# Performance work log

Measured on AMD Instinct MI355X. Metric: run time of the kernel, lower is better.

The kernel has to match this reference:

```python
"""Two-layer hybrid causal decoder trunk.

Layer 0 (even): one combined input projection split into (A) a multi-scale causal pooling mixer
(4 channel groups, trailing windows 2/4/8/16, cumulative-sum means minus the token, per-group
linear map, per-channel scale) and (B) stick-breaking attention (8 heads, sigmoid break
probabilities, log-space stick products, strictly causal, swept in 128-query blocks). Outputs are
concatenated into one output projection.
Layer 1 (odd): gated DeltaNet (8 heads, short causal conv on q/k/v, L2-normed q/k, per-head decay,
chunked delta rule, gated RMSNorm output).
Every layer: pre-RMSNorm ConvFFN (gated MLP, causal depthwise conv width 3 between up-projection and
activation), then a per-layer input embedding p[i] projected to D_MODEL, gated by a sigmoid of the
residual stream and added. Final RMSNorm.

Inputs: x (BATCH, SEQ, D_MODEL) float32, p (DEPTH, BATCH, SEQ, 256) float32, plus weights.
Output: (BATCH, SEQ, D_MODEL).
"""
import jax, jax.numpy as jnp
from jax import lax
import numpy as np

D_MODEL = 1024
BATCH = 8
SEQ = 4096
DEPTH = 2

PLE_DIM = 256
MIX_WIDTH = D_MODEL
POOL_WIDTH = MIX_WIDTH // 2
POOL_WINDOWS = (2, 4, 8, 16)
N_POOL_GROUPS = len(POOL_WINDOWS)
POOL_GROUP_DIM = POOL_WIDTH // N_POOL_GROUPS
SB_WIDTH = MIX_WIDTH - POOL_WIDTH
SB_HEAD_DIM = 64
SB_HEADS = SB_WIDTH // SB_HEAD_DIM
SB_BLOCK = 128
GDN_HEAD_DIM = 128
GDN_HEADS = MIX_WIDTH // GDN_HEAD_DIM
GDN_CONV = 4
GDN_CHUNK = 64
FFN_DIM = 2816
FFN_CONV = 3
EPS = 1e-6
N_EVEN = (DEPTH + 1) // 2
N_ODD = DEPTH // 2
EVEN_IN = POOL_WIDTH + 3 * SB_WIDTH
ODD_IN = 4 * MIX_WIDTH + 2 * GDN_HEADS


def rmsnorm(x, gain):
    xf = x.astype(jnp.float32)
    y = xf * lax.rsqrt(jnp.mean(xf * xf, axis=-1, keepdims=True) + EPS)
    return (y * gain.astype(jnp.float32)).astype(x.dtype)


def l2norm(x):
    return x * lax.rsqrt(jnp.sum(x * x, axis=-1, keepdims=True) + EPS)


def causal_dwconv(x, w):
    K = w.shape[0]
    T = x.shape[1]
    xp = jnp.pad(x, ((0, 0), (K - 1, 0), (0, 0)))
    return sum(xp[:, i:i + T] * w[i] for i in range(K))


def pool_mixer(u, pool_w, pool_scale):
    B, T, _ = u.shape
    ug = u.reshape(B, T, N_POOL_GROUPS, POOL_GROUP_DIM).astype(jnp.float32)
    cs = jnp.pad(jnp.cumsum(ug, axis=1), ((0, 0), (1, 0), (0, 0), (0, 0)))
    t = jnp.arange(T)
    win = jnp.array(POOL_WINDOWS, dtype=jnp.int32)
    start = jnp.maximum(t[:, None] + 1 - win[None, :], 0)
    g_idx = jnp.arange(N_POOL_GROUPS)[None, :]
    window_sum = cs[:, 1:] - cs[:, start, g_idx]
    count = (t[:, None] + 1 - start).astype(jnp.float32)
    y = window_sum / count[None, :, :, None] - ug
    y = jnp.einsum('btgc,gcd->btgd', y, pool_w.astype(jnp.float32))
    return (y.reshape(B, T, POOL_WIDTH) * pool_scale.astype(jnp.float32)).astype(u.dtype)


def stick_breaking_attention(q, k, v):
    T = q.shape[2]
    scale = SB_HEAD_DIM ** -0.5
    vf = v.astype(jnp.float32)
    outs = []
    for blk in range(T // SB_BLOCK):
        q0 = blk * SB_BLOCK
        end = q0 + SB_BLOCK
        z = jnp.einsum('bhqd,bhkd->bhqk', q[:, :, q0:end], k[:, :, :end]).astype(jnp.float32) * scale
        q_pos = q0 + jnp.arange(SB_BLOCK)
        k_pos = jnp.arange(end)
        valid = k_pos[None, :] < q_pos[:, None]
        log_1m = jnp.where(valid, jax.nn.log_sigmoid(-z), 0.0)
        log_keep = lax.cumsum(log_1m, axis=3, reverse=True) - log_1m
        a = jnp.where(valid, jnp.exp(jax.nn.log_sigmoid(z) + log_keep), 0.0)
        outs.append(jnp.einsum('bhqk,bhkd->bhqd', a, vf[:, :, :end]))
    return jnp.concatenate(outs, axis=2).astype(v.dtype)


def gated_delta_rule_chunked(q, k, v, g, beta):
    B, H, T, dk = q.shape
    dv = v.shape[-1]
    n = T // GDN_CHUNK
    q = q * dk ** -0.5

    def chunks(a):
        return a.reshape(B, H, n, GDN_CHUNK, *a.shape[3:])

    q, k, v, g, beta = chunks(q), chunks(k), chunks(v), chunks(g), chunks(beta)
    gc = jnp.cumsum(g, axis=-1)
    idx = jnp.arange(GDN_CHUNK)
    incl = idx[:, None] >= idx[None, :]
    strict = idx[:, None] > idx[None, :]
    decay = jnp.where(incl, jnp.exp(jnp.where(incl, gc[..., :, None] - gc[..., None, :], 0.0)), 0.0)
    k_beta = k * beta[..., None]
    a_mat = jnp.where(strict, jnp.einsum('bhncd,bhnsd->bhncs', k_beta, k) * decay, 0.0)
    rhs = jnp.concatenate([v * beta[..., None], k_beta * jnp.exp(gc)[..., None]], axis=-1)
    sol = lax.linalg.triangular_solve(jnp.eye(GDN_CHUNK, dtype=a_mat.dtype) + a_mat, rhs,
                                      left_side=True, lower=True, unit_diagonal=True)
    u, w = sol[..., :dv], sol[..., dv:]
    qk = jnp.einsum('bhncd,bhnsd->bhncs', q, k) * decay
    q_dec = q * jnp.exp(gc)[..., None]
    k_dec = k * jnp.exp(gc[..., -1:] - gc)[..., None]
    g_last = jnp.exp(gc[..., -1])
    xs = (jnp.moveaxis(qk, 2, 0), jnp.moveaxis(u, 2, 0), jnp.moveaxis(w, 2, 0),
          jnp.moveaxis(q_dec, 2, 0), jnp.moveaxis(k_dec, 2, 0), jnp.moveaxis(g_last, 2, 0))

    def step(state, inp):
        qk_c, u_c, w_c, q_c, k_c, gl = inp
        v_new = u_c - jnp.einsum('bhcd,bhde->bhce', w_c, state)
        o = jnp.einsum('bhcd,bhde->bhce', q_c, state) + jnp.einsum('bhcs,bhse->bhce', qk_c, v_new)
        state = state * gl[..., None, None] + jnp.einsum('bhcd,bhce->bhde', k_c, v_new)
        return state, o

    s0 = jnp.zeros((B, H, dk, dv), jnp.float32)
    _, o = lax.scan(step, s0, xs)
    return jnp.moveaxis(o, 0, 2).reshape(B, H, T, dv)


def even_mixer(h, w_in, pool_w, pool_scale, w_out):
    B, T, _ = h.shape
    proj = h @ w_in
    u, q, k, v = jnp.split(proj, [POOL_WIDTH, POOL_WIDTH + SB_WIDTH, POOL_WIDTH + 2 * SB_WIDTH], axis=-1)
    pool_out = pool_mixer(u, pool_w, pool_scale)

    def heads(a):
        return a.reshape(B, T, SB_HEADS, SB_HEAD_DIM).transpose(0, 2, 1, 3)

    attn = stick_breaking_attention(heads(q), heads(k), heads(v))
    attn = attn.transpose(0, 2, 1, 3).reshape(B, T, SB_WIDTH)
    return jnp.concatenate([pool_out, attn], axis=-1) @ w_out


def odd_mixer(h, w_in, conv_w, a_log, dt_bias, norm_w, w_out):
    B, T, _ = h.shape
    proj = h @ w_in
    qkv, z, b, a = jnp.split(proj, [3 * MIX_WIDTH, 4 * MIX_WIDTH, 4 * MIX_WIDTH + GDN_HEADS], axis=-1)
    qkv = jax.nn.silu(causal_dwconv(qkv, conv_w))
    q, k, v = jnp.split(qkv, 3, axis=-1)

    def heads(x_):
        return x_.reshape(B, T, GDN_HEADS, GDN_HEAD_DIM).transpose(0, 2, 1, 3).astype(jnp.float32)

    q, k, v = l2norm(heads(q)), l2norm(heads(k)), heads(v)
    beta = jax.nn.sigmoid(b.astype(jnp.float32)).transpose(0, 2, 1)
    g = (-jnp.exp(a_log.astype(jnp.float32))
         * jax.nn.softplus(a.astype(jnp.float32) + dt_bias.astype(jnp.float32))).transpose(0, 2, 1)
    o = gated_delta_rule_chunked(q, k, v, g, beta).transpose(0, 2, 1, 3)
    o = o * lax.rsqrt(jnp.mean(o * o, axis=-1, keepdims=True) + EPS) * norm_w.astype(jnp.float32)
    o = o * jax.nn.silu(z.reshape(B, T, GDN_HEADS, GDN_HEAD_DIM).astype(jnp.float32))
    return o.reshape(B, T, MIX_WIDTH).astype(h.dtype) @ w_out


def conv_ffn(h, w_up, conv_w, w_down):
    up = causal_dwconv(h @ w_up, conv_w)
    gate, val = jnp.split(up, 2, axis=-1)
    return (jax.nn.silu(gate) * val) @ w_down


def setup_inputs(seed: int = 0) -> dict:
    key = jax.random.key(seed)
    ks = jax.random.split(key, 24)
    f32 = jnp.float32

    def dense(k_, shape, fan_in):
        return jax.random.normal(k_, shape, f32) * fan_in ** -0.5

    def gain(k_, shape):
        return 1.0 + 0.02 * jax.random.normal(k_, shape, f32)

    dt = jnp.exp(jax.random.uniform(ks[11], (N_ODD, GDN_HEADS), f32, np.log(1e-3), np.log(1e-1)))
    return {
        'x': jax.random.normal(ks[0], (BATCH, SEQ, D_MODEL), f32),
        'p': jax.random.normal(ks[1], (DEPTH, BATCH, SEQ, PLE_DIM), f32),
        'mix_norm_e': gain(ks[2], (N_EVEN, D_MODEL)),
        'w_in_e': dense(ks[3], (N_EVEN, D_MODEL, EVEN_IN), D_MODEL),
        'pool_w': dense(ks[4], (N_EVEN, N_POOL_GROUPS, POOL_GROUP_DIM, POOL_GROUP_DIM), POOL_GROUP_DIM),
        'pool_scale': 1.0 + 0.1 * jax.random.normal(ks[5], (N_EVEN, POOL_WIDTH), f32),
        'w_out_e': dense(ks[6], (N_EVEN, MIX_WIDTH, D_MODEL), MIX_WIDTH),
        'mix_norm_o': gain(ks[7], (N_ODD, D_MODEL)),
        'w_in_o': dense(ks[8], (N_ODD, D_MODEL, ODD_IN), D_MODEL),
        'conv_qkv_o': dense(ks[9], (N_ODD, GDN_CONV, 3 * MIX_WIDTH), GDN_CONV),
        'a_log_o': jnp.log(jax.random.uniform(ks[10], (N_ODD, GDN_HEADS), f32, 1.0, 16.0)),
        'dt_bias_o': dt + jnp.log(-jnp.expm1(-dt)),
        'gdn_norm_o': gain(ks[12], (N_ODD, GDN_HEAD_DIM)),
        'w_out_o': dense(ks[13], (N_ODD, MIX_WIDTH, D_MODEL), MIX_WIDTH),
        'ffn_norm': gain(ks[14], (DEPTH, D_MODEL)),
        'w_up': dense(ks[15], (DEPTH, D_MODEL, 2 * FFN_DIM), D_MODEL),
        'ffn_conv': dense(ks[16], (DEPTH, FFN_CONV, 2 * FFN_DIM), FFN_CONV),
        'w_down': dense(ks[17], (DEPTH, FFN_DIM, D_MODEL), FFN_DIM),
        'ple_norm': gain(ks[18], (DEPTH, D_MODEL)),
        'w_ple_gate': dense(ks[19], (DEPTH, D_MODEL, D_MODEL), D_MODEL),
        'w_ple': dense(ks[20], (DEPTH, PLE_DIM, D_MODEL), PLE_DIM),
        'final_norm': gain(ks[21], (D_MODEL,)),
    }


def reference(x, p, mix_norm_e, w_in_e, pool_w, pool_scale, w_out_e,
              mix_norm_o, w_in_o, conv_qkv_o, a_log_o, dt_bias_o, gdn_norm_o, w_out_o,
              ffn_norm, w_up, ffn_conv, w_down, ple_norm, w_ple_gate, w_ple, final_norm):
    for i in range(DEPTH):
        j = i // 2
        if i % 2 == 0:
            x = x + even_mixer(rmsnorm(x, mix_norm_e[j]), w_in_e[j], pool_w[j], pool_scale[j], w_out_e[j])
        else:
            x = x + odd_mixer(rmsnorm(x, mix_norm_o[j]), w_in_o[j], conv_qkv_o[j], a_log_o[j],
                              dt_bias_o[j], gdn_norm_o[j], w_out_o[j])
        x = x + conv_ffn(rmsnorm(x, ffn_norm[i]), w_up[i], ffn_conv[i], w_down[i])
        gate = jax.nn.sigmoid(rmsnorm(x, ple_norm[i]) @ w_ple_gate[i])
        x = x + (p[i] @ w_ple[i]) * gate
    return rmsnorm(x, final_norm)
```

## Files before the change

kernel.hip:

```cpp
#include <hip/hip_runtime.h>
#include <hip/hip_cooperative_groups.h>
#include <stdint.h>
#include <cstdio>
namespace cg = cooperative_groups;

#ifndef REP_PHASE
#define REP_PHASE -1
#endif
#ifndef MULTI_LAUNCH
#define MULTI_LAUNCH 0
#endif

#define DI __device__ __forceinline__
typedef unsigned short bf16_t;
typedef short bf16x8 __attribute__((ext_vector_type(8)));
typedef float f32x4 __attribute__((ext_vector_type(4)));
typedef float f32x2 __attribute__((ext_vector_type(2)));
typedef float f32x16 __attribute__((ext_vector_type(16)));
typedef unsigned u32x4 __attribute__((ext_vector_type(4)));
typedef unsigned u32x2 __attribute__((ext_vector_type(2)));
typedef __bf16 hbf2 __attribute__((ext_vector_type(2)));

DI unsigned pk2(float lo, float hi) { f32x2 v = {lo, hi}; hbf2 r = __builtin_convertvector(v, hbf2); return __builtin_bit_cast(unsigned, r); }
DI bf16_t f2bf(float x) { return (bf16_t)(pk2(x, 0.f) & 0xffffu); }
// ... 121 lines not shown
      for (int n = 0; n < 8; ++n) acc[m][n] = mfma16(bfr[n], af[m], acc[m][n]);
    __builtin_amdgcn_s_setprio(0);
    st = (st == 2) ? 0 : st + 1;
  }
  __syncthreads();
}

DI int permrow(int r) { const int s = r & 31; return (r & ~31) | (((s >> 2) & 3) << 3) | ((s >> 4) << 2) | (s & 3); }
DI void tile_decode(int i, int MT, int NT, int& mt, int& nt) {
  const int g = i / (64 * NT); const int il = i - g * 64 * NT; int gm = MT - 64 * g; gm = gm < 64 ? gm : 64;
  nt = il / gm; mt = 64 * g + (il - nt * gm);
}

DI void transpose_convert(const float* __restrict__ W, int ldw, int K, int mode, int coloff, const float* __restrict__ gain,
                          bf16_t* __restrict__ dst, int kt, int ntile, float* tile, int tid) {
  const int n0 = ntile * 64;
  const int tx = tid & 63, ty = tid >> 6;
  const int n = n0 + tx;
  int src; bool valid = true;
  if (mode == 0) { src = coloff + n; }
  else if (mode == 1) { const int j = n >> 8, nl = n & 255, wc = nl >> 7, hp = (nl >> 6) & 1, nt4 = (nl & 63) >> 4, fr = nl & 15; const int ch = 128 * j + 64 * wc + 32 * hp + 16 * (nt4 & 1) + fr; src = (nt4 < 2) ? ch : 2816 + ch; }
  else { if (n < 3072) src = n; else if (n < 3088) src = 4096 + (n - 3072); else { src = 0; valid = false; } }
  __syncthreads();
#pragma unroll 4
  for (int i = 0; i < 16; ++i) {
    const int kl = ty + 4 * i, k = 64 * kt + kl;
    float v = 0.f;
    if (valid) { v = W[(size_t)k * ldw + src]; if (gain) v *= gain[k]; }
    tile[kl * 65 + tx] = v;
  }
  __syncthreads();
  const int nl = tid >> 2, kc = tid & 3;
#pragma unroll
  for (int cc = 0; cc < 2; ++cc) {
    const int kch = kc * 2 + cc;
    float v[8];
#pragma unroll
    for (int i = 0; i < 8; ++i) v[i] = tile[(8 * kch + i) * 65 + nl];
    u32x4 o = {pk2(v[0], v[1]), pk2(v[2], v[3]), pk2(v[4], v[5]), pk2(v[6], v[7])};
    *(u32x4*)(dst + (size_t)(n0 + nl) * K + 64 * kt + 8 * kch) = o;
  }
}

DI void phase_prologue(const P& p, unsigned char* smem, int tid) {
  float* tile = (float*)smem;
  bf16_t* wsb = (bf16_t*)p.ws;
  for (int task = 0; task < 17; ++task) {
    const float* W; int ldw, K, Nd, mode = 0, coloff = 0; const float* gain = nullptr; size_t doff;
    switch (task) {
      case 0: W = p.in[3]; ldw = 2048; K = 1024; Nd = 2048; gain = p.in[2]; doff = OFF_WT_INE; break;
      case 1: W = p.in[6]; ldw = 1024; K = 1024; Nd = 1024; doff = OFF_WT_OUTE; break;
      case 2: W = p.in[8]; ldw = 4112; K = 1024; Nd = 3328; mode = 2; gain = p.in[7]; doff = OFF_WT_INO; break;
      case 3: W = p.in[8]; ldw = 4112; K = 1024; Nd = 1024; coloff = 3072; gain = p.in[7]; doff = OFF_WT_Z; break;
      case 4: W = p.in[13]; ldw = 1024; K = 1024; Nd = 1024; doff = OFF_WT_OUTO; break;
      case 5: W = p.in[15]; ldw = 5632; K = 1024; Nd = 5632; mode = 1; gain = p.in[14]; doff = OFF_WT_UP; break;
      case 6: W = p.in[15] + 1024ull * 5632; ldw = 5632; K = 1024; Nd = 5632; mode = 1; gain = p.in[14] + 1024; doff = OFF_WT_UP + 5632ull * 1024 * 2; break;
      case 7: W = p.in[17]; ldw = 1024; K = 2816; Nd = 1024; doff = OFF_WT_DOWN; break;
      case 8: W = p.in[17] + 2816ull * 1024; ldw = 1024; K = 2816; Nd = 1024; doff = OFF_WT_DOWN + 1024ull * 2816 * 2; break;
      case 9: W = p.in[19]; ldw = 1024; K = 1024; Nd = 1024; gain = p.in[18]; doff = OFF_WT_PLEG; break;
      case 10: W = p.in[19] + 1024ull * 1024; ldw = 1024; K = 1024; Nd = 1024; gain = p.in[18] + 1024; doff = OFF_WT_PLEG + 1024ull * 1024 * 2; break;
      case 11: W = p.in[20]; ldw = 1024; K = 256; Nd = 1024; doff = OFF_WT_PLE; break;
      case 12: W = p.in[20] + 256ull * 1024; ldw = 1024; K = 256; Nd = 1024; doff = OFF_WT_PLE + 1024ull * 256 * 2; break;
      default: W = p.in[4] + (size_t)(task - 13) * 128 * 128; ldw = 128; K = 128; Nd = 128; doff = OFF_WT_POOL + (size_t)(task - 13) * 128 * 128 * 2; break;
    }
    const int nkt = K / 64, ntl = nkt * (Nd / 64);
    for (int t = blockIdx.x; t < ntl; t += gridDim.x)
      transpose_convert(W, ldw, K, mode, coloff, gain, (bf16_t*)(p.ws + doff), t % nkt, t / nkt, tile, tid);
  }
  {
    const float* x = p.in[0]; bf16_t* xb = (bf16_t*)(p.ws + OFF_XB); float* ss = (float*)(p.ws + OFF_SS);
    const int lane = tid & 63, wid = tid >> 6;
    for (int row = blockIdx.x * 4 + wid; row < NTOK; row += gridDim.x * 4) {
      float s = 0.f;
#pragma unroll
      for (int i = 0; i < 4; ++i) {
        const f32x4 v = *(const f32x4*)(x + (size_t)row * 1024 + 256 * i + 4 * lane);
        s += v.x * v.x + v.y * v.y + v.z * v.z + v.w * v.w;
        u32x2 o = {pk2(v.x, v.y), pk2(v.z, v.w)};
        *(u32x2*)(xb + (size_t)row * 1024 + 256 * i + 4 * lane) = o;
      }
#pragma unroll
      for (int off = 32; off > 0; off >>= 1) s += __shfl_xor(s, off);
      if (lane == 0) ss[row] = s;
    }
    for (int i = blockIdx.x * 256 + tid; i < 6 * NTOK; i += gridDim.x * 256) ss[NTOK + i] = 0.f;
    const float* pp = p.in[1]; bf16_t* pb = (bf16_t*)(p.ws + OFF_PB);
    const size_t n4 = 2ull * 32768 * 256 / 4;
    for (size_t i = (size_t)blockIdx.x * 256 + tid; i < n4; i += (size_t)gridDim.x * 256) {
      const f32x4 v = *(const f32x4*)(pp + 4 * i);
      u32x2 o = {pk2(v.x, v.y), pk2(v.z, v.w)};
// ... 234 lines not shown
    }
  }
}

DI void phase_z_gate(const P& p, unsigned char* smem, int tid) {
  GEMM_IDS
  const bf16_t* xb = (const bf16_t*)(p.ws + OFF_XB); const bf16_t* wt = (const bf16_t*)(p.ws + OFF_WT_Z);
  const float* ssc = (const float*)(p.ws + OFF_SS) + 3 * NTOK;
  const bf16_t* ob_in = (const bf16_t*)(p.ws + OFF_UT);
  bf16_t* ob = (bf16_t*)(p.ws + OFF_OB);
  const float* nw = p.in[12];
  for (int i = blockIdx.x; i < 256 * 4; i += gridDim.x) {
    int mt, nt; tile_decode(i, 256, 4, mt, nt);
    const int m0 = mt * 128, n0 = nt * 256;
    const bf16_t* pa = xb + (size_t)(m0 + lrow) * 1024;
    f32x4 acc[4][8]; zero_acc8(acc);
    gemm_core(acc, pa, pa + 64 * 1024, wt + (size_t)(n0 + permrow(lrow)) * 1024, 64 * 1024, 32, smem, tid);
    EPI_IDS
    const int hd = 2 * nt + wc;
#pragma unroll
    for (int m = 0; m < 4; ++m) {
      const int row = m0 + 64 * wr + 16 * m + fr;
      const int chunk = ((row >> 12) * 8 + hd) * 64 + ((row & 4095) >> 6);
      const bf16_t* op = ob_in + (size_t)chunk * 8192 + (row & 63);
      float s = 0.f;
      {
        const bf16_t* oq = op + (size_t)(8 * fq) * 64;
#pragma unroll 1
        for (int q = 0; q < 4; ++q) {
#pragma unroll
          for (int j = 0; j < 8; ++j) { const float o = bf2f(oq[j * 64]); s += o * o; }
          oq += 32 * 64;
        }
      }
      s += __shfl_xor(s, 16); s += __shfl_xor(s, 32);
      const float on = rsqrtf(s * (1.f / 128.f) + EPSF);
      const float rs = rsqrtf(ssc[row] * (1.f / 1024.f) + EPSF);
      __builtin_amdgcn_sched_barrier(0);
#pragma unroll
      for (int q = 0; q < 4; ++q) {
        const int cl = 32 * q + 8 * fq;
        const f32x4 z0 = acc[m][2 * q] * rs, z1 = acc[m][2 * q + 1] * rs;
        const f32x4 w0 = *(const f32x4*)(nw + cl), w1 = *(const f32x4*)(nw + cl + 4);
        float r[8];
#pragma unroll
        for (int j = 0; j < 4; ++j) {
          r[j] = bf2f(op[(size_t)(cl + j) * 64]) * on * w0[j] * siluf_(z0[j]);
          r[4 + j] = bf2f(op[(size_t)(cl + 4 + j) * 64]) * on * w1[j] * siluf_(z1[j]);
        }
        u32x4 o = {pk2(r[0], r[1]), pk2(r[2], r[3]), pk2(r[4], r[5]), pk2(r[6], r[7])};
        *(u32x4*)(ob + (size_t)row * 1024 + n0 + 128 * wc + cl) = o;
      }
      __builtin_amdgcn_sched_barrier(0);
    }
  }
}

#ifndef DUMMY_MODE
#define DUMMY_MODE -1
#endif
DI void phase_dummy(const P& p, int mode, unsigned char* smem, int tid) {
  GEMM_IDS
  const bf16_t* xb = (const bf16_t*)(p.ws + OFF_XB);
  const bf16_t* wg = (const bf16_t*)(p.ws + OFF_WT_PLEG);
  for (int i = blockIdx.x; i < 256 * 4; i += gridDim.x) {
    int mt, nt; tile_decode(i, 256, 4, mt, nt);
    if (mode == 1) { mt = 0; nt = 0; }
    if (mode == 2) { mt = blockIdx.x & 255; nt = 0; }
    const int m0 = mt * 128, n0 = nt * 256;
    const bf16_t* pa = xb + (size_t)(m0 + lrow) * 1024;
    f32x4 acc[4][8]; zero_acc8(acc);
    gemm_core(acc, pa, pa + 64 * 1024, wg + (size_t)(n0 + lrow) * 1024, 64 * 1024, 32, smem, tid);
// ... 44 lines not shown
    *(u32x2*)(sV + vst + i * 4352) = (u32x2){rv[i].x, rv[i].y}; *(u32x2*)(sV + vst + i * 4352 + 8) = (u32x2){rv[i].z, rv[i].w};
  }
  __syncthreads();
  int cur = 0;
  for (; kt >= 0; --kt) {
    if (kt > 0) {
#pragma unroll
      for (int i = 0; i < 2; ++i) { rk[i] = *(const u32x4*)(kbase + (size_t)((kt - 1) * 64 + 32 * i) * 1536); rv[i] = *(const u32x4*)(vbase + (size_t)(32 * i) * 4096 + (kt - 1) * 64); }
    }
    const unsigned char* cK = sK + cur * 8192; const unsigned char* cV = sV + cur * 8704;
    const int s0 = kt * 64;
#pragma unroll
    for (int sub = 1; sub >= 0; --sub) {
      const int ks = s0 + 32 * sub;
      if (ks <= qw) {
        f32x16 sc;
#pragma unroll
        for (int i = 0; i < 16; ++i) sc[i] = 0.f;
#pragma unroll
        for (int s = 0; s < 4; ++s) {
          const bf16x8 kf = *(const bf16x8*)(cK + (32 * sub + r) * 128 + (((2 * s + hh) ^ (r & 7)) << 4));
          sc = mfma32(kf, qf[s], sc);
        }
        const bool diag = (ks == qw);
        float lm[16], ls[16];
#pragma unroll
        for (int i = 0; i < 16; ++i) {
          const float z = sc[i];
          const float e = fexp2(-fabsf(z));
          const float sp = fmaxf(z, 0.f) + flog2(1.f + e);
          const bool valid = !diag || (crow(i, hh) < r);
          lm[i] = valid ? -sp : 0.f;
          ls[i] = valid ? (z - sp) : -1e30f;
        }
        float G[4], Pp[4], Tt[4];
#pragma unroll
        for (int g = 0; g < 4; ++g) { G[g] = (lm[4 * g] + lm[4 * g + 1]) + (lm[4 * g + 2] + lm[4 * g + 3]); Pp[g] = __shfl_xor(G[g], 32); Tt[g] = G[g] + Pp[g]; }
        float after = carry;
        f32x16 av;
#pragma unroll
        for (int g = 3; g >= 0; --g) {
          float base = after + (hh == 0 ? Pp[g] : 0.f);
          float k3 = base, k2 = k3 + lm[4 * g + 3], k1 = k2 + lm[4 * g + 2], k0 = k1 + lm[4 * g + 1];
          av[4 * g + 3] = fexp2(ls[4 * g + 3] + k3); av[4 * g + 2] = fexp2(ls[4 * g + 2] + k2);
          av[4 * g + 1] = fexp2(ls[4 * g + 1] + k1); av[4 * g + 0] = fexp2(ls[4 * g + 0] + k0);
          after += Tt[g];
        }
        carry = after;
#pragma unroll
        for (int s = 0; s < 2; ++s) {
          const bf16x8 ap = pack_step(av, s);
#pragma unroll
          for (int dt = 0; dt < 2; ++dt) {
            const unsigned char* vp = cV + (32 * dt + r) * 136 + (32 * sub + 16 * s + 4 * hh) * 2;
            const bf16x8 vf = mk8(*(const u32x2*)vp, *(const u32x2*)(vp + 16));
            oacc[dt] = mfma32(vf, ap, oacc[dt]);
          }
        }
      }
    }
    if (kt > 0) {
      unsigned char* nK = sK + (cur ^ 1) * 8192; unsigned char* nV = sV + (cur ^ 1) * 8704;
#pragma unroll
      for (int i = 0; i < 2; ++i) {
        *(u32x4*)(nK + kst + i * 4096) = rk[i];
        *(u32x2*)(nV + vst + i * 4352) = (u32x2){rv[i].x, rv[i].y}; *(u32x2*)(nV + vst + i * 4352 + 8) = (u32x2){rv[i].z, rv[i].w};
      }
    }
// ... 70 lines not shown
  static DI void run(float (&sol)[64], const float* A_v) {
    float s = sol[I];
#pragma unroll
    for (int g8 = 0; g8 < (I + 31) / 32; ++g8) {
      f32x4 a[8];
#pragma unroll
      for (int q = 0; q < 8; ++q) if (32 * g8 + 4 * q < I) a[q] = *(const f32x4*)(A_v + I * 68 + 32 * g8 + 4 * q);
#pragma unroll
      for (int q = 0; q < 8; ++q) {
        const int j = 32 * g8 + 4 * q;
        if (j + 0 < I) s -= a[q].x * sol[j + 0];
        if (j + 1 < I) s -= a[q].y * sol[j + 1];
        if (j + 2 < I) s -= a[q].z * sol[j + 2];
        if (j + 3 < I) s -= a[q].w * sol[j + 3];
      }
      __builtin_amdgcn_sched_barrier(0);
    }
    sol[I] = s;
    SolveRow<I + 1>::run(sol, A_v);
  }
};
template <> struct SolveRow<64> { static DI void run(float (&)[64], const float*) {} };

constexpr int GD_RAW = 0, GD_Q = 18224, GD_K = GD_Q + 17408, GD_V = GD_K + 17408, GD_GC = GD_V + 17408, GD_BETA = GD_GC + 256;
DI void gdn_chunk_item(const P& p, int qi, int item, unsigned char* smem, int tid) {
  const int lane = tid & 63, w = tid >> 6, r = lane & 31, hh = lane >> 5;
  const int h = item & 7, n = (item >> 3) & 63, bq = item >> 9;
  const int b = 2 * qi + bq;
  const int chunk = (b * 8 + h) * 64 + n;
  const bf16_t* qkv = (const bf16_t*)(p.ws + OFF_QKV) + (size_t)(bq * 4096) * 3072;
  const float* gb = (const float*)(p.ws + OFF_GB);
  const float* cw = p.in[9];
  float* gc_s = (float*)(smem + GD_GC); float* beta_s = (float*)(smem + GD_BETA);
  __syncthreads();
  if (w == 0) {
    const int tok = b * 4096 + 64 * n + lane;
    float g = gb[(size_t)tok * 16 + 8 + h]; const float be = gb[(size_t)tok * 16 + h];
#pragma unroll
    for (int off = 1; off < 64; off <<= 1) { const float t = __shfl_up(g, off); if (lane >= off) g += t; }
    gc_s[lane] = g; beta_s[lane] = be;
  }
#pragma unroll 1
  for (int pp = 0; pp < 3; ++pp) {
    for (int i = 0; i < 5; ++i) {
      const int idx = tid + 256 * i;
      if (idx < 1072) {
        const int rr = idx >> 4, c = idx & 15; const int t = 64 * n - 3 + rr;
        u32x4 v = {0u, 0u, 0u, 0u};
        if (t >= 0) v = *(const u32x4*)(qkv + (size_t)t * 3072 + pp * 1024 + h * 128 + 8 * c);
        *(u32x4*)(smem + GD_RAW + rr * 272 + 16 * c) = v;
      }
    }
    __syncthreads();
    {
      const int row = tid >> 2, qtr = tid & 3; const int ch0 = 32 * qtr;
      float y[32];
#pragma unroll
      for (int sub = 0; sub < 4; ++sub) {
        float a[8];
#pragma unroll
        for (int e = 0; e < 8; ++e) a[e] = 0.f;
#pragma unroll
        for (int tap = 0; tap < 4; ++tap) {
          const u32x4 xv = *(const u32x4*)(smem + GD_RAW + (row + tap) * 272 + (ch0 + 8 * sub) * 2);
          const float* wp = cw + (size_t)tap * 3072 + pp * 1024 + h * 128 + ch0 + 8 * sub;
          const f32x4 w0 = *(const f32x4*)wp, w1 = *(const f32x4*)(wp + 4);
          a[0] += w0.x * bflo(xv.x); a[1] += w0.y * bfhi(xv.x); a[2] += w0.z * bflo(xv.y); a[3] += w0.w * bfhi(xv.y);
          a[4] += w1.x * bflo(xv.z); a[5] += w1.y * bfhi(xv.z); a[6] += w1.z * bflo(xv.w); a[7] += w1.w * bfhi(xv.w);
        }
#pragma unroll
        for (int e = 0; e < 8; ++e) y[8 * sub + e] = siluf_(a[e]);
        __builtin_amdgcn_sched_barrier(0);
      }
      if (pp < 2) {
        float s = 0.f;
#pragma unroll
        for (int e = 0; e < 32; ++e) s += y[e] * y[e];
        s += __shfl_xor(s, 1); s += __shfl_xor(s, 2);
        const float inv = rsqrtf(s + EPSF) * (pp == 0 ? 0.08838834764831845f : 1.f);
#pragma unroll
        for (int e = 0; e < 32; ++e) y[e] *= inv;
      }
      unsigned char* dst = smem + (pp == 0 ? GD_Q : pp == 1 ? GD_K : GD_V) + row * 272 + ch0 * 2;
#pragma unroll
      for (int sub = 0; sub < 4; ++sub) {
        u32x4 o = {pk2(y[8 * sub], y[8 * sub + 1]), pk2(y[8 * sub + 2], y[8 * sub + 3]), pk2(y[8 * sub + 4], y[8 * sub + 5]), pk2(y[8 * sub + 6], y[8 * sub + 7])};
        *(u32x4*)(dst + 16 * sub) = o;
      }
// ... 64 lines not shown
      for (int c8 = 0; c8 < 8; ++c8) {
        float kv[8];
#pragma unroll
        for (int e = 0; e < 8; ++e) kv[e] = bf2f(*(const bf16_t*)(smem + GD_K + (8 * c8 + e) * 272 + d * 2)) * __expf(gl - gc_v[8 * c8 + e]);
        u32x4 o = {pk2(kv[0], kv[1]), pk2(kv[2], kv[3]), pk2(kv[4], kv[5]), pk2(kv[6], kv[7])};
        *(u32x4*)(kd + 8 * c8) = o;
      }
    }
    if (tid == 0) ((float*)(p.ws + OFF_GL))[chunk] = __expf(gc_s[63]);
    __syncthreads();
    {
      bf16_t* wn = (bf16_t*)(p.ws + OFF_WN) + (size_t)chunk * 8192;
      bf16_t* qd = (bf16_t*)(p.ws + OFF_QD) + (size_t)chunk * 8192;
#pragma unroll 1
      for (int i = 0; i < 4; ++i) {
        const int idx = tid + 256 * i; const int lo = (idx >> 4) * 272 + (idx & 15) * 16;
        *(u32x4*)(wn + (size_t)idx * 8) = *(const u32x4*)(smem + GD_V + lo);
        *(u32x4*)(qd + (size_t)idx * 8) = *(const u32x4*)(smem + GD_Q + lo);
      }
    }
  }
}

constexpr int SC_W = 0, SC_QD = 17408, SC_QK = 34816, SC_KD = 34816 + 9216;
DI bf16x8 pack44(const f32x4& a, const f32x4& b) { u32x4 v = {pk2(a.x, a.y), pk2(a.z, a.w), pk2(b.x, b.y), pk2(b.z, b.w)}; return __builtin_bit_cast(bf16x8, v); }
DI void scan_item(const P& p, int item, unsigned char* smem, int tid) {
  const int lane = tid & 63, w = tid >> 6, fr = lane & 15, fq = lane >> 4;
  const int bh = item >> 1, e0 = 64 * (item & 1) + 16 * w;
  const bf16_t* WN = (const bf16_t*)(p.ws + OFF_WN); const bf16_t* QD = (const bf16_t*)(p.ws + OFF_QD);
  const bf16_t* KD = (const bf16_t*)(p.ws + OFF_KD); const bf16_t* QK = (const bf16_t*)(p.ws + OFF_QK);
  const bf16_t* UT = (const bf16_t*)(p.ws + OFF_UT); const float* GL = (const float*)(p.ws + OFF_GL);
  f32x4 S[8];
#pragma unroll
  for (int dt = 0; dt < 8; ++dt) S[dt] = (f32x4){0.f, 0.f, 0.f, 0.f};
  u32x4 st[14];
  const int chunk0 = bh * 64;
#define SC_LOAD(CH) do { \
    const size_t cb = (size_t)(CH) * 8192; \
    _Pragma("unroll") for (int i = 0; i < 4; ++i) { st[i] = *(const u32x4*)(WN + cb + (size_t)(tid + 256 * i) * 8); st[4 + i] = *(const u32x4*)(QD + cb + (size_t)(tid + 256 * i) * 8); st[10 + i] = *(const u32x4*)(KD + cb + (size_t)(tid + 256 * i) * 8); } \
    _Pragma("unroll") for (int i = 0; i < 2; ++i) st[8 + i] = *(const u32x4*)(QK + (size_t)(CH) * 4096 + (size_t)(tid + 256 * i) * 8); \
  } while (0)
#define SC_STORE() do { \
    _Pragma("unroll") for (int i = 0; i < 4; ++i) { const int idx = tid + 256 * i; const int o16 = (idx >> 4) * 272 + (idx & 15) * 16; *(u32x4*)(smem + SC_W + o16) = st[i]; *(u32x4*)(smem + SC_QD + o16) = st[4 + i]; \
      const int o8 = (idx >> 3) * 144 + (idx & 7) * 16; *(u32x4*)(smem + SC_KD + o8) = st[10 + i]; } \
    _Pragma("unroll") for (int i = 0; i < 2; ++i) { const int idx = tid + 256 * i; const int o8 = (idx >> 3) * 144 + (idx & 7) * 16; *(u32x4*)(smem + SC_QK + o8) = st[8 + i]; } \
  } while (0)
  SC_LOAD(chunk0);
  __syncthreads();
  for (int n = 0; n < 64; ++n) {
    const int chunk = chunk0 + n;
    SC_STORE();
    __syncthreads();
    if (n + 1 < 64) SC_LOAD(chunk + 1);
    f32x4 vn[4];
    {
      const bf16_t* up = UT + (size_t)chunk * 8192 + (size_t)(e0 + fr) * 64 + 4 * fq;
#pragma unroll
      for (int ct = 0; ct < 4; ++ct) { const u32x2 u = *(const u32x2*)(up + 16 * ct); vn[ct] = (f32x4){bflo(u.x), bfhi(u.x), bflo(u.y), bfhi(u.y)}; }
    }
    const float gl = GL[chunk];
    bf16x8 Sp[4];
#pragma unroll
    for (int kk = 0; kk < 4; ++kk) Sp[kk] = pack44(S[2 * kk], S[2 * kk + 1]);
#pragma unroll
    for (int ct = 0; ct < 4; ++ct)
#pragma unroll
      for (int kk = 0; kk < 4; ++kk) {
        const unsigned char* ap = smem + SC_W + (16 * ct + fr) * 272 + (32 * kk + 4 * fq) * 2;
        vn[ct] = mfma16(mk8(*(const u32x2*)ap, *(const u32x2*)(ap + 32)), Sp[kk], vn[ct]);
      }
    bf16x8 vp[2];
    vp[0] = pack44(vn[0], vn[1]); vp[1] = pack44(vn[2], vn[3]);
#pragma unroll
    for (int ct = 0; ct < 4; ++ct) {
      f32x4 o = {0.f, 0.f, 0.f, 0.f};
#pragma unroll
      for (int kk = 0; kk < 4; ++kk) {
        const unsigned char* ap = smem + SC_QD + (16 * ct + fr) * 272 + (32 * kk + 4 * fq) * 2;
        o = mfma16(mk8(*(const u32x2*)ap, *(const u32x2*)(ap + 32)), Sp[kk], o);
      }
#pragma unroll
      for (int kc = 0; kc < 2; ++kc) {
        const unsigned char* ap = smem + SC_QK + (16 * ct + fr) * 144 + (32 * kc + 4 * fq) * 2;
        o = mfma16(mk8(*(const u32x2*)ap, *(const u32x2*)(ap + 32)), vp[kc], o);
      }
      bf16_t* op = (bf16_t*)(p.ws + OFF_UT) + (size_t)chunk * 8192 + (size_t)(e0 + fr) * 64 + 16 * ct + 4 * fq;
      *(u32x2*)op = (u32x2){pk2(o.x, o.y), pk2(o.z, o.w)};
    }
#pragma unroll
    for (int dt = 0; dt < 8; ++dt) {
      S[dt] = S[dt] * gl;
#pragma unroll
      for (int kc = 0; kc < 2; ++kc) {
        const unsigned char* ap = smem + SC_KD + (16 * dt + fr) * 144 + (32 * kc + 4 * fq) * 2;
        S[dt] = mfma16(mk8(*(const u32x2*)ap, *(const u32x2*)(ap + 32)), vp[kc], S[dt]);
      }
    }
    __syncthreads();
  }
}

DI void phase_final(const P& p, int tid) {
  const int lane = tid & 63, wid = tid >> 6;
  float* x = p.out; const float* g = p.in[21];
  for (int row = blockIdx.x * 4 + wid; row < NTOK; row += gridDim.x * 4) {
    f32x4 v[4]; float s = 0.f;
#pragma unroll
    for (int i = 0; i < 4; ++i) { v[i] = *(const f32x4*)(x + (size_t)row * 1024 + 256 * i + 4 * lane); s += v[i].x * v[i].x + v[i].y * v[i].y + v[i].z * v[i].z + v[i].w * v[i].w; }
#pragma unroll
    for (int off = 32; off > 0; off >>= 1) s += __shfl_xor(s, off);
// ... 22 lines not shown
DI XcdBarrier xcd_barrier_post(unsigned* bar, volatile LAS unsigned* st) {
  XcdBarrier b; b.bar = bar; b.x = xb_xcc_id(); b.st = st;
  if (threadIdx.x == 0) (void)xb_add(&bar[XB_XCNT(b.x)], 1u);
  return b;
}
DI void xcd_barrier_complete(unsigned* bar, unsigned x, unsigned& nloc, unsigned& nx) {
  const unsigned G = gridDim.x * gridDim.y * gridDim.z;
  unsigned sum, cnt, mine, sp = 0u;
  for (;;) {
    sum = 0u; cnt = 0u; mine = 0u;
#pragma unroll
    for (unsigned j = 0; j < 16; ++j) { const unsigned c = xb_ld(&bar[XB_XCNT(j)]); sum += c; cnt += (c > 0u) ? 1u : 0u; mine = (j == x) ? c : mine; }
    if (sum == G) break;
    __builtin_amdgcn_s_sleep(1);
    if ((++sp & 255u) == 0u) { if (xb_ld(&bar[XB_TMO])) break; if (sp > XB_SPIN_CAP) { atomicAdd(&bar[XB_TMO], 1u); break; } }
  }
  nloc = mine > 0u ? mine : 1u; nx = cnt > 0u ? cnt : 1u;
}
DI void xcd_barrier(const XcdBarrier& b) {
  asm volatile("s_waitcnt vmcnt(0)" ::: "memory");
  __syncthreads();
  if (threadIdx.x == 0) {
    unsigned* bar = b.bar;
    asm volatile("" : "+s"(bar));
    __builtin_amdgcn_s_waitcnt(0);
    unsigned nloc = b.st[0], nx = b.st[1];
    if (nloc == 0u) { xcd_barrier_complete(bar, b.x, nloc, nx); b.st[0] = nloc; b.st[1] = nx; }
    const unsigned old = xb_add(&bar[XB_XSUB(b.x)], 1u);
    const unsigned gen = old / nloc;
    if (old + 1u == (gen + 1u) * nloc) {
      __builtin_amdgcn_fence(__ATOMIC_RELEASE, "agent");
      asm volatile("s_waitcnt vmcnt(0)" ::: "memory");
      const unsigned og = xb_add(&bar[XB_TOP], 1u);
      const unsigned tg = og / nx;
      if (og + 1u == (tg + 1u) * nx) xb_add(&bar[XB_TOPGEN], 1u);
      else XB_SPIN(xb_ld(&bar[XB_TOPGEN]) == tg, bar);
      __builtin_amdgcn_fence(__ATOMIC_ACQUIRE, "agent");
      xb_add(&bar[XB_XGEN(b.x)], 1u);
      asm volatile("s_waitcnt vmcnt(0)" ::: "memory");
    } else {
      XB_SPIN(xb_ld(&bar[XB_XGEN(b.x)]) == gen, bar);
      __builtin_amdgcn_fence(__ATOMIC_ACQUIRE, "agent");
      asm volatile("s_waitcnt vmcnt(0)" ::: "memory");
    }
  }
  __syncthreads();
}

constexpr int N_PHASES = 24;
typedef const __attribute__((address_space(4))) P* KP;
DI P loadP(KP kp) {
  P p;
#pragma unroll
  for (int i = 0; i < 22; ++i) p.in[i] = kp->in[i];
  p.out = kp->out; p.ws = kp->ws;
  return p;
}
#define SSP(k) ((float*)(p.ws + OFF_SS) + (k) * NTOK)
#define PH_BEGIN { KP kp = (KP)__builtin_amdgcn_kernarg_segment_ptr(); asm volatile("" : "+s"(kp)); \
    unsigned zz_; asm volatile("v_mov_b32 %0, 0" : "=v"(zz_)); \
    int tid = wbase + (int)__builtin_amdgcn_mbcnt_hi(~0u, __builtin_amdgcn_mbcnt_lo(~0u, zz_)); asm volatile("" : "+v"(tid)); \
    const P p = loadP(kp);
#define PH_END } xcd_barrier(xb);

// ... 86 lines not shown
```

Baseline: 4.734 ms.

## Flatten prologue tasks, transpose UT layout, stage conv weights and simplify stick-breaking math

The weight-conversion prologue now iterates over one flat tile index spanning all 17 tasks, so blocks stay busy instead of idling at the tail of each task. The scan stores its output transposed so the gated-RMSNorm epilogue reads it with vector loads, and the scan prefetches its UT chunk into shared memory with the other operands. The GDN conv weights are staged in LDS, and the stick-breaking softplus is rewritten with the causal mask applied only on the diagonal block. The barrier pins the XCD index in a scalar register. The scan now writes scalar bf16 values with strided addresses, which may cost some write efficiency.

New measurement: 4.464 ms. -5.7%, faster.

```diff
diff --git a/kernel.hip b/kernel.hip
--- a/kernel.hip
+++ b/kernel.hip
@@ -167,7 +167,7 @@
   else if (mode == 1) { const int j = n >> 8, nl = n & 255, wc = nl >> 7, hp = (nl >> 6) & 1, nt4 = (nl & 63) >> 4, fr = nl & 15; const int ch = 128 * j + 64 * wc + 32 * hp + 16 * (nt4 & 1) + fr; src = (nt4 < 2) ? ch : 2816 + ch; }
   else { if (n < 3072) src = n; else if (n < 3088) src = 4096 + (n - 3072); else { src = 0; valid = false; } }
   __syncthreads();
-#pragma unroll 4
+#pragma unroll
   for (int i = 0; i < 16; ++i) {
     const int kl = ty + 4 * i, k = 64 * kt + kl;
     float v = 0.f;
@@ -190,27 +190,32 @@
 DI void phase_prologue(const P& p, unsigned char* smem, int tid) {
   float* tile = (float*)smem;
   bf16_t* wsb = (bf16_t*)p.ws;
-  for (int task = 0; task < 17; ++task) {
-    const float* W; int ldw, K, Nd, mode = 0, coloff = 0; const float* gain = nullptr; size_t doff;
+  for (int g = blockIdx.x; g < 6992; g += gridDim.x) {
+    int task, base;
+    if (g < 512) { task = 0; base = 0; } else if (g < 768) { task = 1; base = 512; } else if (g < 1600) { task = 2; base = 768; }
+    else if (g < 1856) { task = 3; base = 1600; } else if (g < 2112) { task = 4; base = 1856; } else if (g < 3520) { task = 5; base = 2112; }
+    else if (g < 4928) { task = 6; base = 3520; } else if (g < 5632) { task = 7; base = 4928; } else if (g < 6336) { task = 8; base = 5632; }
+    else if (g < 6592) { task = 9; base = 6336; } else if (g < 6848) { task = 10; base = 6592; } else if (g < 6912) { task = 11; base = 6848; }
+    else if (g < 6976) { task = 12; base = 6912; } else { task = 13 + ((g - 6976) >> 2); base = 6976 + 4 * (task - 13); }
+    const float* W; int ldw, K, mode = 0, coloff = 0; const float* gain = nullptr; size_t doff;
     switch (task) {
-      case 0: W = p.in[3]; ldw = 2048; K = 1024; Nd = 2048; gain = p.in[2]; doff = OFF_WT_INE; break;
-      case 1: W = p.in[6]; ldw = 1024; K = 1024; Nd = 1024; doff = OFF_WT_OUTE; break;
-      case 2: W = p.in[8]; ldw = 4112; K = 1024; Nd = 3328; mode = 2; gain = p.in[7]; doff = OFF_WT_INO; break;
-      case 3: W = p.in[8]; ldw = 4112; K = 1024; Nd = 1024; coloff = 3072; gain = p.in[7]; doff = OFF_WT_Z; break;
-      case 4: W = p.in[13]; ldw = 1024; K = 1024; Nd = 1024; doff = OFF_WT_OUTO; break;
-      case 5: W = p.in[15]; ldw = 5632; K = 1024; Nd = 5632; mode = 1; gain = p.in[14]; doff = OFF_WT_UP; break;
-      case 6: W = p.in[15] + 1024ull * 5632; ldw = 5632; K = 1024; Nd = 5632; mode = 1; gain = p.in[14] + 1024; doff = OFF_WT_UP + 5632ull * 1024 * 2; break;
-      case 7: W = p.in[17]; ldw = 1024; K = 2816; Nd = 1024; doff = OFF_WT_DOWN; break;
-      case 8: W = p.in[17] + 2816ull * 1024; ldw = 1024; K = 2816; Nd = 1024; doff = OFF_WT_DOWN + 1024ull * 2816 * 2; break;
-      case 9: W = p.in[19]; ldw = 1024; K = 1024; Nd = 1024; gain = p.in[18]; doff = OFF_WT_PLEG; break;
-      case 10: W = p.in[19] + 1024ull * 1024; ldw = 1024; K = 1024; Nd = 1024; gain = p.in[18] + 1024; doff = OFF_WT_PLEG + 1024ull * 1024 * 2; break;
-      case 11: W = p.in[20]; ldw = 1024; K = 256; Nd = 1024; doff = OFF_WT_PLE; break;
-      case 12: W = p.in[20] + 256ull * 1024; ldw = 1024; K = 256; Nd = 1024; doff = OFF_WT_PLE + 1024ull * 256 * 2; break;
-      default: W = p.in[4] + (size_t)(task - 13) * 128 * 128; ldw = 128; K = 128; Nd = 128; doff = OFF_WT_POOL + (size_t)(task - 13) * 128 * 128 * 2; break;
-    }
-    const int nkt = K / 64, ntl = nkt * (Nd / 64);
-    for (int t = blockIdx.x; t < ntl; t += gridDim.x)
-      transpose_convert(W, ldw, K, mode, coloff, gain, (bf16_t*)(p.ws + doff), t % nkt, t / nkt, tile, tid);
+      case 0: W = p.in[3]; ldw = 2048; K = 1024; gain = p.in[2]; doff = OFF_WT_INE; break;
+      case 1: W = p.in[6]; ldw = 1024; K = 1024; doff = OFF_WT_OUTE; break;
+      case 2: W = p.in[8]; ldw = 4112; K = 1024; mode = 2; gain = p.in[7]; doff = OFF_WT_INO; break;
+      case 3: W = p.in[8]; ldw = 4112; K = 1024; coloff = 3072; gain = p.in[7]; doff = OFF_WT_Z; break;
+      case 4: W = p.in[13]; ldw = 1024; K = 1024; doff = OFF_WT_OUTO; break;
+      case 5: W = p.in[15]; ldw = 5632; K = 1024; mode = 1; gain = p.in[14]; doff = OFF_WT_UP; break;
+      case 6: W = p.in[15] + 1024ull * 5632; ldw = 5632; K = 1024; mode = 1; gain = p.in[14] + 1024; doff = OFF_WT_UP + 5632ull * 1024 * 2; break;
+      case 7: W = p.in[17]; ldw = 1024; K = 2816; doff = OFF_WT_DOWN; break;
+      case 8: W = p.in[17] + 2816ull * 1024; ldw = 1024; K = 2816; doff = OFF_WT_DOWN + 1024ull * 2816 * 2; break;
+      case 9: W = p.in[19]; ldw = 1024; K = 1024; gain = p.in[18]; doff = OFF_WT_PLEG; break;
+      case 10: W = p.in[19] + 1024ull * 1024; ldw = 1024; K = 1024; gain = p.in[18] + 1024; doff = OFF_WT_PLEG + 1024ull * 1024 * 2; break;
+      case 11: W = p.in[20]; ldw = 1024; K = 256; doff = OFF_WT_PLE; break;
+      case 12: W = p.in[20] + 256ull * 1024; ldw = 1024; K = 256; doff = OFF_WT_PLE + 1024ull * 256 * 2; break;
+      default: W = p.in[4] + (size_t)(task - 13) * 128 * 128; ldw = 128; K = 128; doff = OFF_WT_POOL + (size_t)(task - 13) * 128 * 128 * 2; break;
+    }
+    const int nkt = K / 64; const int t = g - base;
+    transpose_convert(W, ldw, K, mode, coloff, gain, (bf16_t*)(p.ws + doff), t % nkt, t / nkt, tile, tid);
   }
   {
     const float* x = p.in[0]; bf16_t* xb = (bf16_t*)(p.ws + OFF_XB); float* ss = (float*)(p.ws + OFF_SS);
@@ -491,32 +496,27 @@
     for (int m = 0; m < 4; ++m) {
       const int row = m0 + 64 * wr + 16 * m + fr;
       const int chunk = ((row >> 12) * 8 + hd) * 64 + ((row & 4095) >> 6);
-      const bf16_t* op = ob_in + (size_t)chunk * 8192 + (row & 63);
+      const bf16_t* op = ob_in + (size_t)chunk * 8192 + (row & 63) * 64 + 8 * fq;
+      u32x4 ov[4];
       float s = 0.f;
-      {
-        const bf16_t* oq = op + (size_t)(8 * fq) * 64;
-#pragma unroll 1
-        for (int q = 0; q < 4; ++q) {
-#pragma unroll
-          for (int j = 0; j < 8; ++j) { const float o = bf2f(oq[j * 64]); s += o * o; }
-          oq += 32 * 64;
-        }
+#pragma unroll
+      for (int q = 0; q < 4; ++q) {
+        ov[q] = *(const u32x4*)(op + (q >> 1) * 4096 + 32 * (q & 1));
+        const float a0 = bflo(ov[q].x), a1 = bfhi(ov[q].x), a2 = bflo(ov[q].y), a3 = bfhi(ov[q].y), a4 = bflo(ov[q].z), a5 = bfhi(ov[q].z), a6 = bflo(ov[q].w), a7 = bfhi(ov[q].w);
+        s += a0 * a0 + a1 * a1 + a2 * a2 + a3 * a3 + a4 * a4 + a5 * a5 + a6 * a6 + a7 * a7;
       }
       s += __shfl_xor(s, 16); s += __shfl_xor(s, 32);
       const float on = rsqrtf(s * (1.f / 128.f) + EPSF);
       const float rs = rsqrtf(ssc[row] * (1.f / 1024.f) + EPSF);
-      __builtin_amdgcn_sched_barrier(0);
 #pragma unroll
       for (int q = 0; q < 4; ++q) {
         const int cl = 32 * q + 8 * fq;
         const f32x4 z0 = acc[m][2 * q] * rs, z1 = acc[m][2 * q + 1] * rs;
         const f32x4 w0 = *(const f32x4*)(nw + cl), w1 = *(const f32x4*)(nw + cl + 4);
+        const f32x4 o0 = {bflo(ov[q].x), bfhi(ov[q].x), bflo(ov[q].y), bfhi(ov[q].y)}, o1 = {bflo(ov[q].z), bfhi(ov[q].z), bflo(ov[q].w), bfhi(ov[q].w)};
         float r[8];
 #pragma unroll
-        for (int j = 0; j < 4; ++j) {
-          r[j] = bf2f(op[(size_t)(cl + j) * 64]) * on * w0[j] * siluf_(z0[j]);
-          r[4 + j] = bf2f(op[(size_t)(cl + 4 + j) * 64]) * on * w1[j] * siluf_(z1[j]);
-        }
+        for (int j = 0; j < 4; ++j) { r[j] = o0[j] * on * w0[j] * siluf_(z0[j]); r[4 + j] = o1[j] * on * w1[j] * siluf_(z1[j]); }
         u32x4 o = {pk2(r[0], r[1]), pk2(r[2], r[3]), pk2(r[4], r[5]), pk2(r[6], r[7])};
         *(u32x4*)(ob + (size_t)row * 1024 + n0 + 128 * wc + cl) = o;
       }
@@ -607,28 +607,28 @@
           const bf16x8 kf = *(const bf16x8*)(cK + (32 * sub + r) * 128 + (((2 * s + hh) ^ (r & 7)) << 4));
           sc = mfma32(kf, qf[s], sc);
         }
-        const bool diag = (ks == qw);
-        float lm[16], ls[16];
+        float sp[16], ls[16];
 #pragma unroll
         for (int i = 0; i < 16; ++i) {
           const float z = sc[i];
-          const float e = fexp2(-fabsf(z));
-          const float sp = fmaxf(z, 0.f) + flog2(1.f + e);
-          const bool valid = !diag || (crow(i, hh) < r);
-          lm[i] = valid ? -sp : 0.f;
-          ls[i] = valid ? (z - sp) : -1e30f;
+          sp[i] = flog2(1.f + fexp2(z));
+          ls[i] = z - sp[i];
+        }
+        if (ks == qw) {
+#pragma unroll
+          for (int i = 0; i < 16; ++i) { const bool valid = crow(i, hh) < r; sp[i] = valid ? sp[i] : 0.f; ls[i] = valid ? ls[i] : -1e30f; }
         }
         float G[4], Pp[4], Tt[4];
 #pragma unroll
-        for (int g = 0; g < 4; ++g) { G[g] = (lm[4 * g] + lm[4 * g + 1]) + (lm[4 * g + 2] + lm[4 * g + 3]); Pp[g] = __shfl_xor(G[g], 32); Tt[g] = G[g] + Pp[g]; }
+        for (int g = 0; g < 4; ++g) { G[g] = (sp[4 * g] + sp[4 * g + 1]) + (sp[4 * g + 2] + sp[4 * g + 3]); Pp[g] = __shfl_xor(G[g], 32); Tt[g] = G[g] + Pp[g]; }
         float after = carry;
         f32x16 av;
 #pragma unroll
         for (int g = 3; g >= 0; --g) {
           float base = after + (hh == 0 ? Pp[g] : 0.f);
-          float k3 = base, k2 = k3 + lm[4 * g + 3], k1 = k2 + lm[4 * g + 2], k0 = k1 + lm[4 * g + 1];
-          av[4 * g + 3] = fexp2(ls[4 * g + 3] + k3); av[4 * g + 2] = fexp2(ls[4 * g + 2] + k2);
-          av[4 * g + 1] = fexp2(ls[4 * g + 1] + k1); av[4 * g + 0] = fexp2(ls[4 * g + 0] + k0);
+          float k3 = base, k2 = k3 + sp[4 * g + 3], k1 = k2 + sp[4 * g + 2], k0 = k1 + sp[4 * g + 1];
+          av[4 * g + 3] = fexp2(ls[4 * g + 3] - k3); av[4 * g + 2] = fexp2(ls[4 * g + 2] - k2);
+          av[4 * g + 1] = fexp2(ls[4 * g + 1] - k1); av[4 * g + 0] = fexp2(ls[4 * g + 0] - k0);
           after += Tt[g];
         }
         carry = after;
@@ -745,7 +745,7 @@
 };
 template <> struct SolveRow<64> { static DI void run(float (&)[64], const float*) {} };
 
-constexpr int GD_RAW = 0, GD_Q = 18224, GD_K = GD_Q + 17408, GD_V = GD_K + 17408, GD_GC = GD_V + 17408, GD_BETA = GD_GC + 256;
+constexpr int GD_RAW = 0, GD_Q = 18224, GD_K = GD_Q + 17408, GD_V = GD_K + 17408, GD_GC = GD_V + 17408, GD_BETA = GD_GC + 256, GD_CW = GD_BETA + 256;
 DI void gdn_chunk_item(const P& p, int qi, int item, unsigned char* smem, int tid) {
   const int lane = tid & 63, w = tid >> 6, r = lane & 31, hh = lane >> 5;
   const int h = item & 7, n = (item >> 3) & 63, bq = item >> 9;
@@ -774,6 +774,8 @@
         *(u32x4*)(smem + GD_RAW + rr * 272 + 16 * c) = v;
       }
     }
+#pragma unroll
+    for (int i = 0; i < 2; ++i) { const int idx = tid + 256 * i; ((float*)(smem + GD_CW))[idx] = cw[(size_t)(idx >> 7) * 3072 + pp * 1024 + h * 128 + (idx & 127)]; }
     __syncthreads();
     {
       const int row = tid >> 2, qtr = tid & 3; const int ch0 = 32 * qtr;
@@ -786,7 +788,7 @@
 #pragma unroll
         for (int tap = 0; tap < 4; ++tap) {
           const u32x4 xv = *(const u32x4*)(smem + GD_RAW + (row + tap) * 272 + (ch0 + 8 * sub) * 2);
-          const float* wp = cw + (size_t)tap * 3072 + pp * 1024 + h * 128 + ch0 + 8 * sub;
+          const float* wp = (const float*)(smem + GD_CW) + tap * 128 + ch0 + 8 * sub;
           const f32x4 w0 = *(const f32x4*)wp, w1 = *(const f32x4*)(wp + 4);
           a[0] += w0.x * bflo(xv.x); a[1] += w0.y * bfhi(xv.x); a[2] += w0.z * bflo(xv.y); a[3] += w0.w * bfhi(xv.y);
           a[4] += w1.x * bflo(xv.z); a[5] += w1.y * bfhi(xv.z); a[6] += w1.z * bflo(xv.w); a[7] += w1.w * bfhi(xv.w);
@@ -897,28 +899,28 @@
   }
 }
 
-constexpr int SC_W = 0, SC_QD = 17408, SC_QK = 34816, SC_KD = 34816 + 9216;
+constexpr int SC_W = 0, SC_QD = 17408, SC_QK = 34816, SC_KD = 34816 + 9216, SC_U = 34816 + 9216 + 18432;
 DI bf16x8 pack44(const f32x4& a, const f32x4& b) { u32x4 v = {pk2(a.x, a.y), pk2(a.z, a.w), pk2(b.x, b.y), pk2(b.z, b.w)}; return __builtin_bit_cast(bf16x8, v); }
 DI void scan_item(const P& p, int item, unsigned char* smem, int tid) {
   const int lane = tid & 63, w = tid >> 6, fr = lane & 15, fq = lane >> 4;
-  const int bh = item >> 1, e0 = 64 * (item & 1) + 16 * w;
+  const int bh = item >> 1, hf = item & 1;
   const bf16_t* WN = (const bf16_t*)(p.ws + OFF_WN); const bf16_t* QD = (const bf16_t*)(p.ws + OFF_QD);
   const bf16_t* KD = (const bf16_t*)(p.ws + OFF_KD); const bf16_t* QK = (const bf16_t*)(p.ws + OFF_QK);
-  const bf16_t* UT = (const bf16_t*)(p.ws + OFF_UT); const float* GL = (const float*)(p.ws + OFF_GL);
+  bf16_t* UT = (bf16_t*)(p.ws + OFF_UT) + hf * 4096; const float* GL = (const float*)(p.ws + OFF_GL);
   f32x4 S[8];
 #pragma unroll
   for (int dt = 0; dt < 8; ++dt) S[dt] = (f32x4){0.f, 0.f, 0.f, 0.f};
-  u32x4 st[14];
+  u32x4 st[16];
   const int chunk0 = bh * 64;
 #define SC_LOAD(CH) do { \
     const size_t cb = (size_t)(CH) * 8192; \
     _Pragma("unroll") for (int i = 0; i < 4; ++i) { st[i] = *(const u32x4*)(WN + cb + (size_t)(tid + 256 * i) * 8); st[4 + i] = *(const u32x4*)(QD + cb + (size_t)(tid + 256 * i) * 8); st[10 + i] = *(const u32x4*)(KD + cb + (size_t)(tid + 256 * i) * 8); } \
-    _Pragma("unroll") for (int i = 0; i < 2; ++i) st[8 + i] = *(const u32x4*)(QK + (size_t)(CH) * 4096 + (size_t)(tid + 256 * i) * 8); \
+    _Pragma("unroll") for (int i = 0; i < 2; ++i) { st[8 + i] = *(const u32x4*)(QK + (size_t)(CH) * 4096 + (size_t)(tid + 256 * i) * 8); st[14 + i] = *(const u32x4*)(UT + cb + (size_t)(tid + 256 * i) * 8); } \
   } while (0)
 #define SC_STORE() do { \
     _Pragma("unroll") for (int i = 0; i < 4; ++i) { const int idx = tid + 256 * i; const int o16 = (idx >> 4) * 272 + (idx & 15) * 16; *(u32x4*)(smem + SC_W + o16) = st[i]; *(u32x4*)(smem + SC_QD + o16) = st[4 + i]; \
       const int o8 = (idx >> 3) * 144 + (idx & 7) * 16; *(u32x4*)(smem + SC_KD + o8) = st[10 + i]; } \
-    _Pragma("unroll") for (int i = 0; i < 2; ++i) { const int idx = tid + 256 * i; const int o8 = (idx >> 3) * 144 + (idx & 7) * 16; *(u32x4*)(smem + SC_QK + o8) = st[8 + i]; } \
+    _Pragma("unroll") for (int i = 0; i < 2; ++i) { const int idx = tid + 256 * i; const int o8 = (idx >> 3) * 144 + (idx & 7) * 16; *(u32x4*)(smem + SC_QK + o8) = st[8 + i]; *(u32x4*)(smem + SC_U + o8) = st[14 + i]; } \
   } while (0)
   SC_LOAD(chunk0);
   __syncthreads();
@@ -928,11 +930,8 @@
     __syncthreads();
     if (n + 1 < 64) SC_LOAD(chunk + 1);
     f32x4 vn[4];
-    {
-      const bf16_t* up = UT + (size_t)chunk * 8192 + (size_t)(e0 + fr) * 64 + 4 * fq;
-#pragma unroll
-      for (int ct = 0; ct < 4; ++ct) { const u32x2 u = *(const u32x2*)(up + 16 * ct); vn[ct] = (f32x4){bflo(u.x), bfhi(u.x), bflo(u.y), bfhi(u.y)}; }
-    }
+#pragma unroll
+    for (int ct = 0; ct < 4; ++ct) { const u32x2 u = *(const u32x2*)(smem + SC_U + (16 * w + fr) * 144 + (16 * ct + 4 * fq) * 2); vn[ct] = (f32x4){bflo(u.x), bfhi(u.x), bflo(u.y), bfhi(u.y)}; }
     const float gl = GL[chunk];
     bf16x8 Sp[4];
 #pragma unroll
@@ -959,8 +958,8 @@
         const unsigned char* ap = smem + SC_QK + (16 * ct + fr) * 144 + (32 * kc + 4 * fq) * 2;
         o = mfma16(mk8(*(const u32x2*)ap, *(const u32x2*)(ap + 32)), vp[kc], o);
       }
-      bf16_t* op = (bf16_t*)(p.ws + OFF_UT) + (size_t)chunk * 8192 + (size_t)(e0 + fr) * 64 + 16 * ct + 4 * fq;
-      *(u32x2*)op = (u32x2){pk2(o.x, o.y), pk2(o.z, o.w)};
+      bf16_t* op = UT + (size_t)chunk * 8192 + (size_t)(16 * ct + 4 * fq) * 64 + 16 * w + fr;
+      op[0] = f2bf(o.x); op[64] = f2bf(o.y); op[128] = f2bf(o.z); op[192] = f2bf(o.w);
     }
 #pragma unroll
     for (int dt = 0; dt < 8; ++dt) {
@@ -1029,11 +1028,12 @@
   __syncthreads();
   if (threadIdx.x == 0) {
     unsigned* bar = b.bar;
-    asm volatile("" : "+s"(bar));
+    unsigned bx = b.x;
+    asm volatile("" : "+s"(bar), "+s"(bx));
     __builtin_amdgcn_s_waitcnt(0);
     unsigned nloc = b.st[0], nx = b.st[1];
-    if (nloc == 0u) { xcd_barrier_complete(bar, b.x, nloc, nx); b.st[0] = nloc; b.st[1] = nx; }
-    const unsigned old = xb_add(&bar[XB_XSUB(b.x)], 1u);
+    if (nloc == 0u) { xcd_barrier_complete(bar, bx, nloc, nx); b.st[0] = nloc; b.st[1] = nx; }
+    const unsigned old = xb_add(&bar[XB_XSUB(bx)], 1u);
     const unsigned gen = old / nloc;
     if (old + 1u == (gen + 1u) * nloc) {
       __builtin_amdgcn_fence(__ATOMIC_RELEASE, "agent");
@@ -1043,10 +1043,10 @@
       if (og + 1u == (tg + 1u) * nx) xb_add(&bar[XB_TOPGEN], 1u);
       else XB_SPIN(xb_ld(&bar[XB_TOPGEN]) == tg, bar);
       __builtin_amdgcn_fence(__ATOMIC_ACQUIRE, "agent");
-      xb_add(&bar[XB_XGEN(b.x)], 1u);
+      xb_add(&bar[XB_XGEN(bx)], 1u);
       asm volatile("s_waitcnt vmcnt(0)" ::: "memory");
     } else {
-      XB_SPIN(xb_ld(&bar[XB_XGEN(b.x)]) == gen, bar);
+      XB_SPIN(xb_ld(&bar[XB_XGEN(bx)]) == gen, bar);
       __builtin_amdgcn_fence(__ATOMIC_ACQUIRE, "agent");
       asm volatile("s_waitcnt vmcnt(0)" ::: "memory");
     }
```
